# Performance work log

Measured on AMD Instinct MI355X. Metric: run time of the kernel, lower is better.

Reference implementation:

```python
import jax, jax.numpy as jnp
from jax import lax
import numpy as np

D_MODEL = 1024
BATCH = 16
SEQ = 4096
DEPTH = 4

A_WIDTH = D_MODEL
A_GROUPS = 8
A_GROUP_DIM = A_WIDTH // A_GROUPS
CHUNK = 128
B_WIDTH = D_MODEL
B_HEADS = 8
B_HEAD_DIM = B_WIDTH // B_HEADS
CONV_WIDTH = 4
LRU_C = 8.0
NORM_EPS = 1e-6
IN_WIDTH = 3 * A_WIDTH + 2 * B_WIDTH + 2 * D_MODEL


def rms_norm(x, g):
    xf = x.astype(jnp.float32)
    xf = xf * lax.rsqrt(jnp.mean(xf * xf, axis=-1, keepdims=True) + NORM_EPS)
    return (xf * g.astype(jnp.float32)).astype(x.dtype)


def spatial_gating(u, v, v_g, w_s, b_s):
    bsz, seq, _ = v.shape
    v = rms_norm(jax.nn.gelu(v), v_g)
    v = v.reshape(bsz, seq // CHUNK, CHUNK, A_GROUPS, A_GROUP_DIM)
    causal = jnp.tril(jnp.ones((CHUNK, CHUNK), dtype=w_s.dtype))
    sv = jnp.einsum('gts,bnsgc->bntgc', w_s * causal, v) + jnp.transpose(b_s)[None, None, :, :, None]
    return jax.nn.gelu(u) * sv.reshape(bsz, seq, A_WIDTH)


def linear_scan_combine(c1, c2):
    a1, b1 = c1
    a2, b2 = c2
    return a1 * a2, a2 * b1 + b2


def rg_lru_branch(xb, conv_w, conv_b, w_r, b_r, w_i, b_i, lam):
    bsz, seq, _ = xb.shape
    xp = jnp.pad(xb, ((0, 0), (CONV_WIDTH - 1, 0), (0, 0)))
    xc = conv_b + sum(xp[:, k:k + seq] * conv_w[k] for k in range(CONV_WIDTH))
    xg = xc.reshape(bsz, seq, B_HEADS, B_HEAD_DIM)
    r = jax.nn.sigmoid(jnp.einsum('bshi,hij->bshj', xg, w_r).reshape(bsz, seq, B_WIDTH) + b_r)
    i = jax.nn.sigmoid(jnp.einsum('bshi,hij->bshj', xg, w_i).reshape(bsz, seq, B_WIDTH) + b_i)
    log_a = -LRU_C * jax.nn.softplus(-lam.astype(jnp.float32)) * r.astype(jnp.float32)
    a = jnp.exp(log_a)
    gated_x = jnp.sqrt(-jnp.expm1(2.0 * log_a)) * (i * xc).astype(jnp.float32)
    _, h = lax.associative_scan(linear_scan_combine, (a, gated_x), axis=1)
    return h.astype(xb.dtype)


def setup_inputs(seed: int = 0) -> dict:
    key = jax.random.key(seed)
    ks = jax.random.split(key, 18)

    def nrm(k, shape, scale):
        return scale * jax.random.normal(k, shape, jnp.float32)

    a_init = jax.random.uniform(ks[13], (DEPTH, B_WIDTH), jnp.float32, 0.9, 0.999) ** (1.0 / LRU_C)
    return {
        'x': nrm(ks[0], (BATCH, SEQ, D_MODEL), 1.0),
        'norm_g': 1.0 + nrm(ks[1], (DEPTH, D_MODEL), 0.02),
        'w_in': nrm(ks[2], (DEPTH, D_MODEL, IN_WIDTH), D_MODEL ** -0.5),
        'b_merge': nrm(ks[3], (DEPTH, 2, D_MODEL), 0.1),
        'v_norm_g': 1.0 + nrm(ks[4], (DEPTH, A_WIDTH), 0.02),
        'w_spatial': nrm(ks[5], (DEPTH, A_GROUPS, CHUNK, CHUNK), 0.5 * CHUNK ** -0.5),
        'b_spatial': 1.0 + nrm(ks[6], (DEPTH, A_GROUPS, CHUNK), 0.02),
        'conv_w': nrm(ks[7], (DEPTH, CONV_WIDTH, B_WIDTH), CONV_WIDTH ** -0.5),
        'conv_b': nrm(ks[8], (DEPTH, B_WIDTH), 0.02),
        'w_rgate': nrm(ks[9], (DEPTH, B_HEADS, B_HEAD_DIM, B_HEAD_DIM), B_HEAD_DIM ** -0.5),
        'b_rgate': nrm(ks[10], (DEPTH, B_WIDTH), 0.02),
        'w_igate': nrm(ks[11], (DEPTH, B_HEADS, B_HEAD_DIM, B_HEAD_DIM), B_HEAD_DIM ** -0.5),
        'b_igate': nrm(ks[12], (DEPTH, B_WIDTH), 0.02),
        'lru_lambda': jnp.log(a_init) - jnp.log1p(-a_init),
        'w_proj_a': nrm(ks[14], (DEPTH, A_WIDTH, D_MODEL), A_WIDTH ** -0.5),
        'w_proj_b': nrm(ks[15], (DEPTH, B_WIDTH, D_MODEL), B_WIDTH ** -0.5),
        'w_out': nrm(ks[16], (DEPTH, D_MODEL, D_MODEL), D_MODEL ** -0.5),
        'final_g': 1.0 + nrm(ks[17], (D_MODEL,), 0.02),
    }


def reference(x, norm_g, w_in, b_merge, v_norm_g, w_spatial, b_spatial, conv_w, conv_b,
              w_rgate, b_rgate, w_igate, b_igate, lru_lambda, w_proj_a, w_proj_b, w_out, final_g):
    sizes = (A_WIDTH, A_WIDTH, A_WIDTH, B_WIDTH, B_WIDTH, D_MODEL, D_MODEL)
    cuts = [int(c) for c in np.cumsum(sizes)[:-1]]
    for l in range(DEPTH):
        h = rms_norm(x, norm_g[l])
        proj = jnp.einsum('bsd,de->bse', h, w_in[l])
        u, v, z_a, x_b, z_b, g_a, g_b = jnp.split(proj, cuts, axis=-1)
        y_a = spatial_gating(u, v, v_norm_g[l], w_spatial[l], b_spatial[l]) * jax.nn.silu(z_a)
        y_b = rg_lru_branch(x_b, conv_w[l], conv_b[l], w_rgate[l], b_rgate[l],
                            w_igate[l], b_igate[l], lru_lambda[l]) * jax.nn.silu(z_b)
        merged = (jax.nn.sigmoid(g_a + b_merge[l, 0]) * (y_a @ w_proj_a[l])
                  + jax.nn.sigmoid(g_b + b_merge[l, 1]) * (y_b @ w_proj_b[l]))
        x = x + merged @ w_out[l]
    return rms_norm(x, final_g)
```

## Files before the change

kernel.hip:

```cpp
#include <hip/hip_runtime.h>
#include <hip/hip_cooperative_groups.h>
#include <cstdio>
namespace cg = cooperative_groups;

#define LAS __attribute__((address_space(3)))
typedef unsigned short bf16_t;
typedef short bf16x8 __attribute__((ext_vector_type(8)));
typedef float f32x4 __attribute__((ext_vector_type(4)));
typedef unsigned u32x4 __attribute__((ext_vector_type(4)));
typedef unsigned u32x2 __attribute__((ext_vector_type(2)));
typedef float f32x2 __attribute__((ext_vector_type(2)));

constexpr int DM = 1024, NBATCH = 16, SEQ = 4096, MTOT = NBATCH * SEQ, DEPTH = 4, NIN = 7168;
constexpr int NGRP = 2, MG = MTOT / NGRP, BG = NBATCH / NGRP;
constexpr int LSEG = 128, NSEG = SEQ / LSEG;
constexpr int NBITEM = BG * 8 * NSEG, NAITEM = (MG / 128) * 8;
constexpr float EPS = 1e-6f;
constexpr int LDS_BYTES = 142848 + 16;

constexpr size_t WS_WIN = 0;
constexpr size_t WS_WP = WS_WIN + (size_t)DEPTH * NIN * DM * 2;
constexpr size_t WS_WO = WS_WP + (size_t)DEPTH * DM * 2048 * 2;
constexpr size_t WS_WSB = WS_WO + (size_t)DEPTH * DM * DM * 2;
constexpr size_t WS_WRT = WS_WSB + (size_t)DEPTH * 8 * 128 * 128 * 2;
// ... 108 lines not shown
            PG8_LDA(At, 1, 1); PG8_STAGE(PG8_SB(1, 0), b3, voffB); PG8_STAGE(PG8_SB(1, 1), b3 + hstep, voffB); PG8_STAGE(PG8_SA(1, 0), a3, voffA);
            PG8_WAIT_V(8); PG8_WAIT_L(0); PG8_BAR; PG8_MMA(1, 0, At, B0); PG8_MMA(1, 1, At, B1); PG8_BAR; PG8_SCHED;
        }
        if (wr == 0) PG8_BAR;
        E(acc, cur, wr, wc, fr, fq, est, est_pm);
        if (!has_next) break;
#pragma unroll
        for (int a = 0; a < 2; ++a)
#pragma unroll
            for (int b = 0; b < 2; ++b)
#pragma unroll
                for (int m = 0; m < 4; ++m)
#pragma unroll
                    for (int n = 0; n < 2; ++n) acc[a][b][m][n] = (f32x4){0.f, 0.f, 0.f, 0.f};
        cur = nxt; cA = nA; cB = nB; ++ui;
        if (wr == 1) PG8_BAR;
    }
    PG8_WAIT_V(0);
    PG8_BAR;
#undef PG8_SA
#undef PG8_SB
#undef PG8_STAGE
#undef PG8_LDA
#undef PG8_LDB
#undef PG8_MMA
#undef PG8_WAIT_V
#undef PG8_WAIT_L
#undef PG8_BAR
#undef PG8_SCHED
}
}

struct Epi1 {
    static constexpr bool HAS_MID = false;
    bf16_t* proj; const float* ssqx; float* ssqv; const float* bm;
    __device__ __forceinline__ void mid(f32x4 (&)[2][2][4][2], const pg8::Unit&, int, int, int, int) const {}
    __device__ __forceinline__ void operator()(const f32x4 (&acc)[2][2][4][2], const pg8::Unit& u, int wr, int wc, int fr, int fq, float (&est)[8], int& est_pm) const {
        const int pn = u.pn; const bool uz = pn < 8, gg = pn >= 20;
        const int seg = uz ? 0 : (pn < 12 ? 1 : (gg ? 5 : (pn >> 2)));
        const int colt = uz ? pn * 128 : (gg ? (pn - 20) * 128 : (pn & 3) * 256);
        bf16_t* base = proj + (size_t)seg * MG * DM;
        const int row0 = u.pm * 256 + wr * 64 + fr, colw = wc * 32 + 8 * fq;
        const float G1c = -2.3022082f, G3c = -2.3022082f * 0.044715f, S1c = -1.4426950409f;
        const float c1_0 = (seg <= 1) ? G1c : S1c, c3_0 = (seg <= 1) ? G3c : 0.f;
        const float c1_1 = (seg == 1) ? G1c : S1c, c3_1 = (seg == 1) ? G3c : 0.f;
        const bool numx = (seg <= 4), raw = (seg == 3);
        float cb[2][8];
#pragma unroll
        for (int bj = 0; bj < 2; ++bj)
#pragma unroll
            for (int j = 0; j < 8; ++j) cb[bj][j] = gg ? -1.4426950409f * bm[bj * DM + colt + colw + j] : 0.f;
        if (u.pm != est_pm) {
            est_pm = u.pm;
            f32x4 pp[2][4];
#pragma unroll
            for (int ai = 0; ai < 2; ++ai)
#pragma unroll
                for (int m = 0; m < 4; ++m) pp[ai][m] = *(const f32x4*)(ssqx + (size_t)(row0 + ai * 128 + m * 16) * 16 + fq * 4);
#pragma unroll
            for (int ai = 0; ai < 2; ++ai)
#pragma unroll
                for (int m = 0; m < 4; ++m) { float s = (pp[ai][m][0] + pp[ai][m][1]) + (pp[ai][m][2] + pp[ai][m][3]); s += shfl_idx_(s, (fq * 16 + fr) ^ 16); s += shfl_idx_(s, (fq * 16 + fr) ^ 32);
                    est[ai * 4 + m] = __builtin_amdgcn_rsqf(s * (1.0f / DM) + EPS); }
        }
#pragma unroll
        for (int ai = 0; ai < 2; ++ai)
#pragma unroll
            for (int m = 0; m < 4; ++m) {
                const int row = row0 + ai * 128 + m * 16;
                const float rstd = est[ai * 4 + m];
                float sq = 0.f;
                float v[2][8];
#pragma unroll
                for (int bj = 0; bj < 2; ++bj) {
                    const float c1 = bj ? c1_1 : c1_0, c3 = bj ? c3_1 : c3_0;
#pragma unroll
                    for (int n = 0; n < 2; ++n)
#pragma unroll
                        for (int j = 0; j < 4; ++j) v[bj][n * 4 + j] = acc[ai][bj][m][n][j] * rstd;
                    if (!raw) {
#pragma unroll
                        for (int j = 0; j < 8; ++j) { const float x = v[bj][j]; const float arg = x * (c1 + c3 * x * x) + cb[bj][j]; const float r = fast_rcp(1.0f + fast_exp2(arg)); v[bj][j] = numx ? x * r : r; }
                    }
                    if (seg == 1) {
#pragma unroll
                        for (int j = 0; j < 8; ++j) sq += v[bj][j] * v[bj][j];
                    }
                }
                if (uz) {
                    u32x4 w; w.x = cvt_pk_bf16(v[0][0] * v[1][0], v[0][1] * v[1][1]); w.y = cvt_pk_bf16(v[0][2] * v[1][2], v[0][3] * v[1][3]);
                    w.z = cvt_pk_bf16(v[0][4] * v[1][4], v[0][5] * v[1][5]); w.w = cvt_pk_bf16(v[0][6] * v[1][6], v[0][7] * v[1][7]);
                    *(u32x4*)(base + (size_t)row * DM + colt + colw) = w;
                } else if (gg) {
                    float q[8];
#pragma unroll
                    for (int j = 0; j < 8; ++j) q[j] = v[0][j] * fast_rcp(fmaxf(v[1][j], 1e-30f));
                    u32x4 w; w.x = cvt_pk_bf16(q[0], q[1]); w.y = cvt_pk_bf16(q[2], q[3]); w.z = cvt_pk_bf16(q[4], q[5]); w.w = cvt_pk_bf16(q[6], q[7]);
                    *(u32x4*)(base + (size_t)row * DM + colt + colw) = w;
                    u32x4 w2; w2.x = cvt_pk_bf16(v[1][0], v[1][1]); w2.y = cvt_pk_bf16(v[1][2], v[1][3]); w2.z = cvt_pk_bf16(v[1][4], v[1][5]); w2.w = cvt_pk_bf16(v[1][6], v[1][7]);
                    *(u32x4*)(base + (size_t)MG * DM + (size_t)row * DM + colt + colw) = w2;
                } else {
#pragma unroll
                    for (int bj = 0; bj < 2; ++bj) {
                        u32x4 w; w.x = cvt_pk_bf16(v[bj][0], v[bj][1]); w.y = cvt_pk_bf16(v[bj][2], v[bj][3]); w.z = cvt_pk_bf16(v[bj][4], v[bj][5]); w.w = cvt_pk_bf16(v[bj][6], v[bj][7]);
                        *(u32x4*)(base + (size_t)row * DM + colt + bj * 128 + colw) = w;
                    }
                }
                if (seg == 1) { sq += shfl_idx_(sq, (fq * 16 + fr) ^ 16); sq += shfl_idx_(sq, (fq * 16 + fr) ^ 32); if (fq == 0) ssqv[(size_t)row * 16 + (pn & 3) * 4 + wc] = sq; }
            }
    }
};
struct Epi2 {
    static constexpr bool HAS_MID = true;
    const bf16_t* sa; const bf16_t* sb; bf16_t* mout;
    __device__ __forceinline__ void mid(f32x4 (&acc)[2][2][4][2], const pg8::Unit& u, int wr, int wc, int fr, int fq) const {
        int row0 = u.pm * 256 + wr * 64 + fr, col0 = u.pn * 256 + wc * 32 + 8 * fq;
        asm volatile("" : "+v"(row0), "+v"(col0));
#pragma unroll
        for (int ai = 0; ai < 2; ++ai) {
            u32x4 av[4][2];
#pragma unroll
            for (int m = 0; m < 4; ++m)
#pragma unroll
                for (int bj = 0; bj < 2; ++bj) av[m][bj] = *(const u32x4*)(sa + (size_t)(row0 + ai * 128 + m * 16) * DM + col0 + bj * 128);
#pragma unroll
            for (int m = 0; m < 4; ++m)
#pragma unroll
                for (int bj = 0; bj < 2; ++bj) {
#pragma unroll
                    for (int q = 0; q < 4; ++q) { acc[ai][bj][m][q >> 1][(q & 1) * 2] *= bf_lo(av[m][bj][q]); acc[ai][bj][m][q >> 1][(q & 1) * 2 + 1] *= bf_hi(av[m][bj][q]); }
                }
            asm volatile("" ::: "memory");
        }
    }
    __device__ __forceinline__ void operator()(const f32x4 (&acc)[2][2][4][2], const pg8::Unit& u, int wr, int wc, int fr, int fq, float (&)[8], int&) const {
        const int row0 = u.pm * 256 + wr * 64 + fr, col0 = u.pn * 256 + wc * 32 + 8 * fq;
        u32x4 bv[2][4][2];
#pragma unroll
        for (int ai = 0; ai < 2; ++ai)
#pragma unroll
            for (int m = 0; m < 4; ++m)
#pragma unroll
                for (int bj = 0; bj < 2; ++bj) bv[ai][m][bj] = *(const u32x4*)(sb + (size_t)(row0 + ai * 128 + m * 16) * DM + col0 + bj * 128);
#pragma unroll
        for (int ai = 0; ai < 2; ++ai)
#pragma unroll
            for (int m = 0; m < 4; ++m)
#pragma unroll
                for (int bj = 0; bj < 2; ++bj) {
                    const size_t off = (size_t)(row0 + ai * 128 + m * 16) * DM + col0 + bj * 128;
                    const u32x4 b = bv[ai][m][bj];
                    u32x4 w;
#pragma unroll
                    for (int q = 0; q < 4; ++q) w[q] = cvt_pk_bf16(acc[ai][bj][m][q >> 1][(q & 1) * 2] * bf_lo(b[q]), acc[ai][bj][m][q >> 1][(q & 1) * 2 + 1] * bf_hi(b[q]));
                    *(u32x4*)(mout + off) = w;
                }
    }
};
struct Epi3 {
    static constexpr bool HAS_MID = false;
    const float* xin_f; float* xout_f; bf16_t* xbf; float* ssqx;
    __device__ __forceinline__ void mid(f32x4 (&)[2][2][4][2], const pg8::Unit&, int, int, int, int) const {}
    __device__ __forceinline__ void operator()(const f32x4 (&acc)[2][2][4][2], const pg8::Unit& u, int wr, int wc, int fr, int fq, float (&)[8], int&) const {
        const int row0 = u.pm * 256 + wr * 64 + fr, col0 = u.pn * 256 + wc * 32 + 8 * fq;
#pragma unroll
        for (int ai = 0; ai < 2; ++ai) {
            f32x4 xv[4][2][2];
            if (xin_f) {
#pragma unroll
                for (int m = 0; m < 4; ++m)
#pragma unroll
                    for (int bj = 0; bj < 2; ++bj) { const size_t off = (size_t)(row0 + ai * 128 + m * 16) * DM + col0 + bj * 128; xv[m][bj][0] = *(const f32x4*)(xin_f + off); xv[m][bj][1] = *(const f32x4*)(xin_f + off + 4); }
            } else {
                u32x4 xb_[4][2];
#pragma unroll
                for (int m = 0; m < 4; ++m)
#pragma unroll
                    for (int bj = 0; bj < 2; ++bj) xb_[m][bj] = *(const u32x4*)(xbf + (size_t)(row0 + ai * 128 + m * 16) * DM + col0 + bj * 128);
#pragma unroll
                for (int m = 0; m < 4; ++m)
#pragma unroll
                    for (int bj = 0; bj < 2; ++bj) { const u32x4 w = xb_[m][bj];
                        xv[m][bj][0] = (f32x4){bf_lo(w.x), bf_hi(w.x), bf_lo(w.y), bf_hi(w.y)}; xv[m][bj][1] = (f32x4){bf_lo(w.z), bf_hi(w.z), bf_lo(w.w), bf_hi(w.w)}; }
            }
#pragma unroll
            for (int m = 0; m < 4; ++m) {
                const int row = row0 + ai * 128 + m * 16; float sq = 0.f;
#pragma unroll
                for (int bj = 0; bj < 2; ++bj) {
                    const size_t off = (size_t)row * DM + col0 + bj * 128;
                    const f32x4 x0 = xv[m][bj][0] + acc[ai][bj][m][0], x1 = xv[m][bj][1] + acc[ai][bj][m][1];
                    sq += (x0[0] * x0[0] + x0[1] * x0[1]) + (x0[2] * x0[2] + x0[3] * x0[3]) + (x1[0] * x1[0] + x1[1] * x1[1]) + (x1[2] * x1[2] + x1[3] * x1[3]);
                    if (xout_f) { *(f32x4*)(xout_f + off) = x0; *(f32x4*)(xout_f + off + 4) = x1; }
                    else { u32x4 w; w.x = cvt_pk_bf16(x0[0], x0[1]); w.y = cvt_pk_bf16(x0[2], x0[3]); w.z = cvt_pk_bf16(x1[0], x1[1]); w.w = cvt_pk_bf16(x1[2], x1[3]); *(u32x4*)(xbf + off) = w; }
                }
                sq += shfl_idx_(sq, (fq * 16 + fr) ^ 16); sq += shfl_idx_(sq, (fq * 16 + fr) ^ 32);
                if (fq == 0) ssqx[(size_t)row * 16 + u.pn * 4 + wc] = sq;
            }
            asm volatile("" ::: "memory");
        }
    }
};

struct TrJob { const float* src; const float* scale; bf16_t* dst; int C, ldd, coff, r0, c0; };
__device__ __forceinline__ TrJob tr_decode(const Params& p, int t) {
    unsigned char* ws = p.ws;
    const int l = t / 2624; int q = t % 2624; TrJob j;
    if (q < 1792) { j.src = p.w_in + (size_t)l * DM * NIN; j.C = NIN; j.scale = p.norm_g + l * DM; j.ldd = DM; j.coff = 0; j.r0 = (q / 112) * 64; j.c0 = (q % 112) * 64;
        const int n = j.c0; int d0 = n;
        if (n < 1024) d0 = (n >> 7) * 256 + (n & 127); else if (n < 2048) d0 = 2048 + (n - 1024); else if (n < 3072) d0 = ((n - 2048) >> 7) * 256 + 128 + ((n - 2048) & 127);
        else if (n >= 6144) d0 = 5120 + ((n - 6144) >> 7) * 256 + 128 + ((n - 6144) & 127); else if (n >= 5120) d0 = 5120 + ((n - 5120) >> 7) * 256 + ((n - 5120) & 127);
        j.dst = (bf16_t*)(ws + WS_WIN) + (size_t)l * NIN * DM + (ptrdiff_t)(d0 - j.c0) * DM; return j; }
    q -= 1792; j.scale = nullptr;
    if (q < 256) { j.src = p.w_proj_a + (size_t)l * DM * DM; j.C = DM; j.dst = (bf16_t*)(ws + WS_WP) + (size_t)l * DM * 2048; j.ldd = 2048; j.coff = 0; j.r0 = (q / 16) * 64; j.c0 = (q % 16) * 64; return j; }
    q -= 256;
    if (q < 256) { j.src = p.w_proj_b + (size_t)l * DM * DM; j.C = DM; j.dst = (bf16_t*)(ws + WS_WP) + (size_t)l * DM * 2048; j.ldd = 2048; j.coff = 1024; j.r0 = (q / 16) * 64; j.c0 = (q % 16) * 64; return j; }
    q -= 256;
    if (q < 256) { j.src = p.w_out + (size_t)l * DM * DM; j.C = DM; j.dst = (bf16_t*)(ws + WS_WO) + (size_t)l * DM * DM; j.ldd = DM; j.coff = 0; j.r0 = (q / 16) * 64; j.c0 = (q % 16) * 64; return j; }
    q -= 256;
    const bool ig = q >= 32; if (ig) q -= 32;
    const int h = q >> 2, tt = q & 3;
    j.src = (ig ? p.w_igate : p.w_rgate) + ((size_t)l * 8 + h) * 16384; j.C = 128; j.dst = (bf16_t*)(ws + (ig ? WS_WIT : WS_WRT)) + ((size_t)l * 8 + h) * 16384; j.ldd = 128; j.coff = 0; j.r0 = (tt >> 1) * 64; j.c0 = (tt & 1) * 64;
    return j;
}

__device__ void phase_prep(const Params& p, LAS unsigned char* lds, int wid_s) {
    int tid_ = wid_s * 64 + lane_id_(); asm volatile("" : "+v"(tid_));
    const int tid = tid_, G = gridDim.x;
    unsigned char* ws = p.ws;
    LAS float* tile = (LAS float*)lds;
    {
        const int NT = DEPTH * 2624;
        const int lr = tid >> 4, c4 = (tid & 15) * 4;
        int t = blockIdx.x;
        TrJob job; f32x4 v0, v1; float s0 = 1.f, s1 = 1.f;
        if (t < NT) { job = tr_decode(p, t);
            v0 = *(const f32x4*)(job.src + (size_t)(job.r0 + lr) * job.C + job.c0 + c4); v1 = *(const f32x4*)(job.src + (size_t)(job.r0 + 32 + lr) * job.C + job.c0 + c4);
            if (job.scale) { s0 = job.scale[job.r0 + lr]; s1 = job.scale[job.r0 + 32 + lr]; } }
        for (; t < NT; t += G) {
            TrJob nxt = job; f32x4 n0 = v0, n1 = v1; float ns0 = 1.f, ns1 = 1.f;
            if (t + G < NT) { nxt = tr_decode(p, t + G);
                n0 = *(const f32x4*)(nxt.src + (size_t)(nxt.r0 + lr) * nxt.C + nxt.c0 + c4); n1 = *(const f32x4*)(nxt.src + (size_t)(nxt.r0 + 32 + lr) * nxt.C + nxt.c0 + c4);
                if (nxt.scale) { ns0 = nxt.scale[nxt.r0 + lr]; ns1 = nxt.scale[nxt.r0 + 32 + lr]; } }
            tile[(c4 + 0) * 65 + lr] = v0[0] * s0; tile[(c4 + 1) * 65 + lr] = v0[1] * s0; tile[(c4 + 2) * 65 + lr] = v0[2] * s0; tile[(c4 + 3) * 65 + lr] = v0[3] * s0;
            tile[(c4 + 0) * 65 + 32 + lr] = v1[0] * s1; tile[(c4 + 1) * 65 + 32 + lr] = v1[1] * s1; tile[(c4 + 2) * 65 + 32 + lr] = v1[2] * s1; tile[(c4 + 3) * 65 + 32 + lr] = v1[3] * s1;
            __syncthreads();
            const int c = tid >> 3, r8 = (tid & 7) * 8;
            float f[8];
#pragma unroll
            for (int j = 0; j < 8; ++j) f[j] = tile[c * 65 + r8 + j];
            u32x4 w; w.x = cvt_pk_bf16(f[0], f[1]); w.y = cvt_pk_bf16(f[2], f[3]); w.z = cvt_pk_bf16(f[4], f[5]); w.w = cvt_pk_bf16(f[6], f[7]);
            *(u32x4*)(job.dst + (size_t)(job.c0 + c) * job.ldd + job.coff + job.r0 + r8) = w;
            __syncthreads();
            job = nxt; v0 = n0; v1 = n1; s0 = ns0; s1 = ns1;
        }
    }
    for (int e = blockIdx.x * 512 + tid; e < DEPTH * 8 * 128 * 128 / 8; e += G * 512) {
        const int s8 = (e & 15) * 8, t = (e >> 4) & 127;
        const f32x4 a = *(const f32x4*)(p.w_spatial + (size_t)e * 8), b = *(const f32x4*)(p.w_spatial + (size_t)e * 8 + 4);
        float f[8] = {a[0], a[1], a[2], a[3], b[0], b[1], b[2], b[3]};
#pragma unroll
        for (int j = 0; j < 8; ++j) f[j] = (s8 + j <= t) ? f[j] : 0.f;
        u32x4 w; w.x = cvt_pk_bf16(f[0], f[1]); w.y = cvt_pk_bf16(f[2], f[3]); w.z = cvt_pk_bf16(f[4], f[5]); w.w = cvt_pk_bf16(f[6], f[7]);
        *(u32x4*)((bf16_t*)(ws + WS_WSB) + (size_t)e * 8) = w;
    }
    {
        const int wave = tid >> 6, lane = tid & 63;
        bf16_t* xbf = (bf16_t*)(ws + WS_XBF); float* ssqx = (float*)(ws + WS_SSQX);
        for (int row = (blockIdx.x * 8 + wave) * 2; row < MTOT; row += G * 16) {
            f32x4 v[2][4];
#pragma unroll
            for (int r = 0; r < 2; ++r)
#pragma unroll
                for (int i = 0; i < 4; ++i) v[r][i] = *(const f32x4*)(p.x + (size_t)(row + r) * DM + i * 256 + lane * 4);
#pragma unroll
            for (int r = 0; r < 2; ++r) {
                float sq = 0.f;
#pragma unroll
                for (int i = 0; i < 4; ++i) {
                    sq += (v[r][i][0] * v[r][i][0] + v[r][i][1] * v[r][i][1]) + (v[r][i][2] * v[r][i][2] + v[r][i][3] * v[r][i][3]);
                    u32x2 w; w.x = cvt_pk_bf16(v[r][i][0], v[r][i][1]); w.y = cvt_pk_bf16(v[r][i][2], v[r][i][3]);
                    *(u32x2*)(xbf + (size_t)(row + r) * DM + i * 256 + lane * 4) = w;
                }
#pragma unroll
                for (int d = 1; d < 64; d <<= 1) sq += shfl_idx_(sq, lane ^ d);
                if (lane < 16) ssqx[(size_t)(row + r) * 16 + lane] = (lane == 0) ? sq : 0.f;
            }
        }
    }
    for (int e = blockIdx.x * 512 + tid; e < NBITEM * 8; e += G * 512) ((unsigned*)(ws + WS_FLG))[e] = 0u;
}

__device__ __forceinline__ void mixerA_phase(const Params& p, LAS unsigned char* lds, int l_in, int wid_s) {
    int tid_ = wid_s * 64 + lane_id_(); asm volatile("" : "+v"(tid_));
    int l = l_in; asm volatile("" : "+s"(l));
    const int tid = tid_, wid = tid >> 6, lane = tid & 63, fr = lane & 15, fq = lane >> 4;
    const int G = gridDim.x;
    unsigned char* ws = p.ws;
    const bf16_t* gu = (const bf16_t*)(ws + WS_PROJ); const bf16_t* gv = gu + (size_t)MG * DM;
    const float* ssqv = (const float*)(ws + WS_SSQV);
    bf16_t* ybuf = (bf16_t*)(ws + WS_Y);
    LAS bf16_t* sVT = (LAS bf16_t*)lds;
    const int tok = tid >> 2, cl = tid & 3;
    const int c0 = wid * 16;
    const int Ge = G & ~7;
    if ((int)blockIdx.x >= Ge) return;
    const int gi = blockIdx.x & 7;
    const int cch = gi * 128 + c0 + 4 * fq;
    bf16x8 wf[20]; f32x4 vg; float bs[8];
    {
        const bf16_t* wsb = (const bf16_t*)(ws + WS_WSB) + ((size_t)l * 8 + gi) * 16384;
        int n = 0;
#pragma unroll
        for (int i = 0; i < 8; ++i)
#pragma unroll
            for (int ks = 0; ks <= (i >> 1); ++ks) { wf[n] = *(const bf16x8*)(wsb + (16 * i + fr) * 128 + ks * 32 + 8 * fq); ++n; }
        vg = *(const f32x4*)(p.v_norm_g + l * DM + cch);
#pragma unroll
        for (int i = 0; i < 8; ++i) bs[i] = p.b_spatial[((size_t)l * 8 + gi) * 128 + 16 * i + fr];
    }
    u32x4 pv[4]; f32x4 pq[4];
#define A_LOAD(it_) do { const int rb_ = ((it_) >> 3) * 128, gi_ = (it_) & 7; \
        _Pragma("unroll") for (int i_ = 0; i_ < 4; ++i_) { pv[i_] = *(const u32x4*)(gv + (size_t)(rb_ + tok) * DM + gi_ * 128 + (4 * i_ + cl) * 8); pq[i_] = *(const f32x4*)(ssqv + (size_t)(rb_ + tok) * 16 + 4 * i_); } } while (0)
    int it = blockIdx.x;
    if (it < NAITEM) A_LOAD(it);
    for (; it < NAITEM; it += Ge) {
        const int chunk = it >> 3, rowbase = chunk * 128;
        u32x2 uu[8];
#pragma unroll
        for (int i = 0; i < 8; ++i) uu[i] = *(const u32x2*)(gu + (size_t)(rowbase + 16 * i + fr) * DM + cch);
        __syncthreads();
        {
            const f32x4 a = pq[0], b = pq[1], c = pq[2], d = pq[3];
            const float ssum = ((a[0] + a[1]) + (a[2] + a[3])) + ((b[0] + b[1]) + (b[2] + b[3])) + ((c[0] + c[1]) + (c[2] + c[3])) + ((d[0] + d[1]) + (d[2] + d[3]));
            const float rs = __builtin_amdgcn_rsqf(ssum * (1.0f / DM) + EPS);
#pragma unroll
            for (int i = 0; i < 4; ++i) {
                const int c8 = 4 * i + cl;
#pragma unroll
                for (int k = 0; k < 4; ++k) {
                    const unsigned pk = cvt_pk_bf16(bf_lo(pv[i][k]) * rs, bf_hi(pv[i][k]) * rs);
                    sVT[(c8 * 8 + 2 * k) * 136 + tok] = (bf16_t)(pk & 0xffffu);
                    sVT[(c8 * 8 + 2 * k + 1) * 136 + tok] = (bf16_t)(pk >> 16);
                }
            }
        }
        __syncthreads();
        if (it + Ge < NAITEM) A_LOAD(it + Ge);
        bf16x8 vf[4];
#pragma unroll
        for (int ks = 0; ks < 4; ++ks) vf[ks] = *(const LAS bf16x8*)(sVT + (c0 + fr) * 136 + ks * 32 + 8 * fq);
        int n = 0;
#pragma unroll
        for (int i = 0; i < 8; ++i) {
            f32x4 acc = (f32x4){0.f, 0.f, 0.f, 0.f};
#pragma unroll
            for (int ks = 0; ks <= (i >> 1); ++ks) { acc = __builtin_amdgcn_mfma_f32_16x16x32_bf16(vf[ks], wf[n], acc, 0, 0, 0); ++n; }
            const int t = 16 * i + fr;
            const float y0 = bf_lo(uu[i].x) * (vg[0] * acc[0] + bs[i]), y1 = bf_hi(uu[i].x) * (vg[1] * acc[1] + bs[i]);
            const float y2 = bf_lo(uu[i].y) * (vg[2] * acc[2] + bs[i]), y3 = bf_hi(uu[i].y) * (vg[3] * acc[3] + bs[i]);
            u32x2 o; o.x = cvt_pk_bf16(y0, y1); o.y = cvt_pk_bf16(y2, y3);
            *(u32x2*)(ybuf + (size_t)(rowbase + t) * 2048 + cch) = o;
        }
    }
#undef A_LOAD
}

#define DPP_SHR(v, ident, d) __uint_as_float((unsigned)__builtin_amdgcn_update_dpp((int)__float_as_uint(ident), (int)__float_as_uint(v), 0x110 + (d), 0xf, 0xf, false))

constexpr int LSB = 256, NSB = SEQ / LSB, XB_OFF1 = LSB * 136 * 2, CW_OFF = 2 * XB_OFF1, AGG_OFF = CW_OFF + 2560, XBAR_LDS_OFF = AGG_OFF + 1024;
__device__ __forceinline__ void mixerB_phase(const Params& p, LAS unsigned char* lds, int l_in, int wid_s) {
    int tid_ = wid_s * 64 + lane_id_(); asm volatile("" : "+v"(tid_));
    int l = l_in; asm volatile("" : "+s"(l));
    const int tid = tid_, wid = __builtin_amdgcn_readfirstlane(tid >> 6), lane = tid & 63, fr = lane & 15, fq = lane >> 4;
    const int G = gridDim.x;
    unsigned char* ws = p.ws;
    const bf16_t* xb = (const bf16_t*)(ws + WS_PROJ) + (size_t)3 * MG * DM; const bf16_t* zb = (const bf16_t*)(ws + WS_PROJ) + (size_t)4 * MG * DM;
    bf16_t* ybuf = (bf16_t*)(ws + WS_Y);
    LAS float* sCW = (LAS float*)(lds + CW_OFF);
    LAS float* sAgg = (LAS float*)(lds + AGG_OFF);
    const int c8 = (tid & 15) * 8, t8 = (tid >> 4) * 8;
    const int chh = wid & 1, tq = wid >> 1;
    for (int task = blockIdx.x; task < BG * 8 * 4; task += G) {
        const int bh = task & (BG * 8 - 1), cq = task / (BG * 8), bl = bh >> 3, h = bh & 7;
        const int j0 = cq * 32 + chh * 16, chl = h * 128 + j0 + 4 * fq;
        __syncthreads();
        for (int e = tid; e < 640; e += 512) { const int k = e >> 7, c = e & 127; sCW[e] = (k < 4) ? p.conv_w[((size_t)l * 4 + k) * DM + h * 128 + c] : p.conv_b[(size_t)l * DM + h * 128 + c]; }
        bf16x8 wrf[4], wif[4]; f32x4 br, bi, nsp;
        {
            const bf16_t* wr_ = (const bf16_t*)(ws + WS_WRT) + ((size_t)l * 8 + h) * 16384 + (j0 + fr) * 128 + 8 * fq;
            const bf16_t* wi_ = (const bf16_t*)(ws + WS_WIT) + ((size_t)l * 8 + h) * 16384 + (j0 + fr) * 128 + 8 * fq;
#pragma unroll
            for (int ks = 0; ks < 4; ++ks) { wrf[ks] = *(const bf16x8*)(wr_ + ks * 32); wif[ks] = *(const bf16x8*)(wi_ + ks * 32); }
            br = *(const f32x4*)(p.b_rgate + (size_t)l * DM + chl); bi = *(const f32x4*)(p.b_igate + (size_t)l * DM + chl);
            const f32x4 lam = *(const f32x4*)(p.lru_lambda + (size_t)l * DM + chl);
#pragma unroll
            for (int r = 0; r < 4; ++r) { const float z = -lam[r]; nsp[r] = -8.0f * (fmaxf(z, 0.f) + log1pf(expf(-fabsf(z)))); }
        }
        u32x4 xr[11];
#define XB_LOAD(seg_) do { const int rb_ = bl * SEQ + (seg_) * LSB, ch_ = h * 128 + c8; \
        _Pragma("unroll") for (int r_ = 0; r_ < 11; ++r_) { const int t_ = t8 - 3 + r_; xr[r_] = (u32x4){0u, 0u, 0u, 0u}; \
            if (t_ >= 0 || (seg_) > 0) xr[r_] = *(const u32x4*)(xb + (size_t)(rb_ + t_) * DM + ch_); } } while (0)
        XB_LOAD(0);
        float S[4] = {0.f, 0.f, 0.f, 0.f};
        __syncthreads();
        for (int seg = 0; seg < NSB; ++seg) {
            const int rowbase = bl * SEQ + seg * LSB;
            LAS bf16_t* sXb = (LAS bf16_t*)(lds + (seg & 1) * XB_OFF1);
            {
                f32x2 cw2[5][4];
#pragma unroll
                for (int k = 0; k < 5; ++k) { const f32x4 a = *(const LAS f32x4*)(sCW + k * 128 + c8), b = *(const LAS f32x4*)(sCW + k * 128 + c8 + 4);
                    cw2[k][0] = (f32x2){a[0], a[1]}; cw2[k][1] = (f32x2){a[2], a[3]}; cw2[k][2] = (f32x2){b[0], b[1]}; cw2[k][3] = (f32x2){b[2], b[3]}; }
                f32x2 ur[11][4];
#pragma unroll
                for (int r = 0; r < 3; ++r)
#pragma unroll
                    for (int k = 0; k < 4; ++k) ur[r][k] = (f32x2){bf_lo(xr[r][k]), bf_hi(xr[r][k])};
#pragma unroll
                for (int tt = 0; tt < 8; ++tt) {
#pragma unroll
                    for (int k = 0; k < 4; ++k) ur[tt + 3][k] = (f32x2){bf_lo(xr[tt + 3][k]), bf_hi(xr[tt + 3][k])};
                    f32x2 o2[4];
#pragma unroll
                    for (int k = 0; k < 4; ++k) o2[k] = cw2[4][k] + cw2[0][k] * ur[tt][k] + cw2[1][k] * ur[tt + 1][k] + cw2[2][k] * ur[tt + 2][k] + cw2[3][k] * ur[tt + 3][k];
                    u32x4 w; w.x = cvt_pk_bf16(o2[0].x, o2[0].y); w.y = cvt_pk_bf16(o2[1].x, o2[1].y); w.z = cvt_pk_bf16(o2[2].x, o2[2].y); w.w = cvt_pk_bf16(o2[3].x, o2[3].y);
                    *(LAS u32x4*)(sXb + (t8 + tt) * 136 + c8) = w;
                }
            }
            __syncthreads();
            if (seg + 1 < NSB) XB_LOAD(seg + 1);
            u32x2 zz[4];
#pragma unroll
            for (int tt = 0; tt < 4; ++tt) zz[tt] = *(const u32x2*)(zb + (size_t)(rowbase + 64 * tq + 16 * tt + fr) * DM + chl);
            float Pt[4][4], Ht[4][4];
            float Pc[4] = {1.f, 1.f, 1.f, 1.f}, Hc[4] = {0.f, 0.f, 0.f, 0.f};
            f32x4 aRa[4], aIa[4]; u32x2 xcwa[4];
#pragma unroll
            for (int tt = 0; tt < 4; ++tt) {
                const int trow = 64 * tq + 16 * tt + fr;
                aRa[tt] = (f32x4){0.f, 0.f, 0.f, 0.f}; aIa[tt] = (f32x4){0.f, 0.f, 0.f, 0.f};
#pragma unroll
                for (int ks = 0; ks < 4; ++ks) {
                    const bf16x8 xf = *(const LAS bf16x8*)(sXb + trow * 136 + ks * 32 + 8 * fq);
                    aRa[tt] = __builtin_amdgcn_mfma_f32_16x16x32_bf16(wrf[ks], xf, aRa[tt], 0, 0, 0);
                    aIa[tt] = __builtin_amdgcn_mfma_f32_16x16x32_bf16(wif[ks], xf, aIa[tt], 0, 0, 0);
                }
                xcwa[tt] = *(const LAS u32x2*)(sXb + trow * 136 + j0 + 4 * fq);
            }
            __builtin_amdgcn_sched_barrier(0);
#pragma unroll
            for (int tt = 0; tt < 4; ++tt) {
                const f32x4 aR = aRa[tt], aI = aIa[tt];
                const u32x2 xcw = xcwa[tt];
                const f32x4 xc = (f32x4){bf_lo(xcw.x), bf_hi(xcw.x), bf_lo(xcw.y), bf_hi(xcw.y)};
                float Av[4], Bw[4];
#pragma unroll
                for (int pp = 0; pp < 2; ++pp) {
                    const f32x2 zr = ((f32x2){aR[2 * pp], aR[2 * pp + 1]} + (f32x2){br[2 * pp], br[2 * pp + 1]}) * -1.4426950409f;
                    const f32x2 zi = ((f32x2){aI[2 * pp], aI[2 * pp + 1]} + (f32x2){bi[2 * pp], bi[2 * pp + 1]}) * -1.4426950409f;
                    f32x2 er, ei; er.x = fast_exp2(zr.x); er.y = fast_exp2(zr.y); ei.x = fast_exp2(zi.x); ei.y = fast_exp2(zi.y);
                    const f32x2 dr = er + 1.0f, di = ei + 1.0f;
                    f32x2 rg, ig; rg.x = fast_rcp(dr.x); rg.y = fast_rcp(dr.y); ig.x = fast_rcp(di.x); ig.y = fast_rcp(di.y);
                    const f32x2 la = (f32x2){nsp[2 * pp], nsp[2 * pp + 1]} * rg;
                    const f32x2 la2 = la * 1.4426950409f;
                    f32x2 a; a.x = fast_exp2(la2.x); a.y = fast_exp2(la2.y);
                    const f32x2 x2 = la * 2.0f;
                    const f32x2 em = x2 * (x2 * (x2 * (x2 * (x2 * (x2 * 0.0013888889f + 0.0083333338f) + 0.041666668f) + 0.16666667f) + 0.5f) + 1.0f);
                    const f32x2 ga = a * a * -1.0f + 1.0f;
                    f32x2 g2; g2.x = (x2.x > -0.25f) ? -em.x : ga.x; g2.y = (x2.y > -0.25f) ? -em.y : ga.y;
                    f32x2 sq; sq.x = __builtin_amdgcn_sqrtf(fmaxf(g2.x, 0.f)); sq.y = __builtin_amdgcn_sqrtf(fmaxf(g2.y, 0.f));
                    const f32x2 bv = sq * (ig * (f32x2){xc[2 * pp], xc[2 * pp + 1]});
                    Av[2 * pp] = a.x; Av[2 * pp + 1] = a.y; Bw[2 * pp] = bv.x; Bw[2 * pp + 1] = bv.y;
                }
#define SCAN_STEP(d) asm volatile("s_nop 1\n" \
                    "v_fmac_f32_dpp %0, %0, %4 row_shr:" #d " row_mask:0xf bank_mask:0xf\n v_fmac_f32_dpp %1, %1, %5 row_shr:" #d " row_mask:0xf bank_mask:0xf\n" \
                    "v_fmac_f32_dpp %2, %2, %6 row_shr:" #d " row_mask:0xf bank_mask:0xf\n v_fmac_f32_dpp %3, %3, %7 row_shr:" #d " row_mask:0xf bank_mask:0xf\n" \
                    "v_mul_f32_dpp %4, %4, %4 row_shr:" #d " row_mask:0xf bank_mask:0xf\n v_mul_f32_dpp %5, %5, %5 row_shr:" #d " row_mask:0xf bank_mask:0xf\n" \
                    "v_mul_f32_dpp %6, %6, %6 row_shr:" #d " row_mask:0xf bank_mask:0xf\n v_mul_f32_dpp %7, %7, %7 row_shr:" #d " row_mask:0xf bank_mask:0xf" \
                    : "+v"(Bw[0]), "+v"(Bw[1]), "+v"(Bw[2]), "+v"(Bw[3]), "+v"(Av[0]), "+v"(Av[1]), "+v"(Av[2]), "+v"(Av[3]))
                SCAN_STEP(1); SCAN_STEP(2); SCAN_STEP(4); SCAN_STEP(8);
#undef SCAN_STEP
#pragma unroll
                for (int r = 0; r < 4; ++r) {
                    const float A = Av[r], Bv = Bw[r];
                    const float P = A * Pc[r], H = A * Hc[r] + Bv;
                    Pt[tt][r] = P; Ht[tt][r] = H;
                    Pc[r] = shfl_idx_(P, lane | 15); Hc[r] = shfl_idx_(H, lane | 15);
                }
            }
            if (fr == 0) {
                LAS float* q = sAgg + ((tq * 2 + chh) * 16 + 4 * fq) * 2;
                *(LAS f32x4*)q = (f32x4){Pc[0], Hc[0], Pc[1], Hc[1]}; *(LAS f32x4*)(q + 4) = (f32x4){Pc[2], Hc[2], Pc[3], Hc[3]};
            }
            __syncthreads();
            float carry[4] = {S[0], S[1], S[2], S[3]};
#pragma unroll
            for (int qd = 0; qd < 4; ++qd) {
                const LAS float* q = sAgg + ((qd * 2 + chh) * 16 + 4 * fq) * 2;
                const f32x4 a0 = *(const LAS f32x4*)q, a1 = *(const LAS f32x4*)(q + 4);
                if (qd == tq) { carry[0] = S[0]; carry[1] = S[1]; carry[2] = S[2]; carry[3] = S[3]; }
                S[0] = a0[0] * S[0] + a0[1]; S[1] = a0[2] * S[1] + a0[3]; S[2] = a1[0] * S[2] + a1[1]; S[3] = a1[2] * S[3] + a1[3];
            }
#pragma unroll
            for (int tt = 0; tt < 4; ++tt) {
                const int t = 64 * tq + 16 * tt + fr;
                const float y0 = (Ht[tt][0] + Pt[tt][0] * carry[0]) * bf_lo(zz[tt].x), y1 = (Ht[tt][1] + Pt[tt][1] * carry[1]) * bf_hi(zz[tt].x);
                const float y2 = (Ht[tt][2] + Pt[tt][2] * carry[2]) * bf_lo(zz[tt].y), y3 = (Ht[tt][3] + Pt[tt][3] * carry[3]) * bf_hi(zz[tt].y);
                u32x2 ov; ov.x = cvt_pk_bf16(y0, y1); ov.y = cvt_pk_bf16(y2, y3);
                *(u32x2*)(ybuf + (size_t)(rowbase + t) * 2048 + 1024 + chl) = ov;
            }
        }
#undef XB_LOAD
    }
}

__device__ void phase_final(const Params& p, int wid_s) {
    int tid_ = wid_s * 64 + lane_id_(); asm volatile("" : "+v"(tid_));
    const int tid = tid_, wave = tid >> 6, lane = tid & 63, G = gridDim.x;
    const float* ssqx = (const float*)(p.ws + WS_SSQX);
    f32x4 gv[4];
#pragma unroll
    for (int i = 0; i < 4; ++i) gv[i] = *(const f32x4*)(p.final_g + i * 256 + lane * 4);
    for (int row = blockIdx.x * 8 + wave; row < MTOT; row += G * 8) {
        float s = (lane < 16) ? ssqx[(size_t)row * 16 + lane] : 0.f;
#pragma unroll
        for (int d = 1; d < 16; d <<= 1) s += shfl_idx_(s, lane ^ d);
        s = shfl_idx_(s, lane & 0);
        const float rstd = __builtin_amdgcn_rsqf(s * (1.0f / DM) + EPS);
        float* xr = p.out + (size_t)row * DM; const bf16_t* xb = (const bf16_t*)(p.ws + WS_XBF) + (size_t)row * DM;
        u32x2 w[4];
#pragma unroll
        for (int i = 0; i < 4; ++i) w[i] = *(const u32x2*)(xb + i * 256 + lane * 4);
#pragma unroll
        for (int i = 0; i < 4; ++i) { f32x4 v = (f32x4){bf_lo(w[i].x), bf_hi(w[i].x), bf_lo(w[i].y), bf_hi(w[i].y)}; v = v * rstd * gv[i]; *(f32x4*)(xr + i * 256 + lane * 4) = v; }
    }
}

#define XB_TMO      128
#define XB_XCNT(j)  (256  + 64 * (j))
#define XB_XSUB(j)  (1280 + 64 * (j))
#define XB_XGEN(j)  (2304 + 64 * (j))
#define XB_TOP      3328
#define XB_TOPGEN   3392
#define XCD_BAR_WORDS 3456
#define XB_SPIN_CAP (1u << 18)
__device__ __forceinline__ unsigned xb_ld(unsigned* p)              { return __hip_atomic_load(p, __ATOMIC_RELAXED, __HIP_MEMORY_SCOPE_AGENT); }
__device__ __forceinline__ unsigned xb_add(unsigned* p, unsigned v) { return __hip_atomic_fetch_add(p, v, __ATOMIC_RELAXED, __HIP_MEMORY_SCOPE_AGENT); }
__device__ __forceinline__ unsigned xb_xcc_id() { return (unsigned)__builtin_amdgcn_s_getreg((3 << 11) | 20) & 0xFu; }
#define XB_SPIN(cond, bar) do { unsigned _sp = 0; while (cond) { __builtin_amdgcn_s_sleep(1); \
    if ((++_sp & 255u) == 0u) { if (xb_ld(&(bar)[XB_TMO])) break; if (_sp > XB_SPIN_CAP) { atomicAdd(&(bar)[XB_TMO], 1u); break; } } } } while (0)
struct XcdBarrier { unsigned* bar; unsigned x; volatile LAS unsigned* st; };
__device__ __forceinline__ XcdBarrier xcd_barrier_post(unsigned* bar, volatile LAS unsigned* st, int wid_s) {
    XcdBarrier b; b.bar = bar; b.x = xb_xcc_id(); b.st = st;
    if (wid_s == 0 && lane_id_() == 0) (void)xb_add(&bar[XB_XCNT(b.x)], 1u);
    return b;
}
__device__ __forceinline__ void xcd_barrier_complete(unsigned* bar, unsigned x, unsigned& nloc, unsigned& nx) {
    const unsigned G = gridDim.x * gridDim.y * gridDim.z;
    unsigned sum, cnt, mine, sp = 0u;
    for (;;) {
        sum = 0u; cnt = 0u; mine = 0u;
#pragma unroll
        for (unsigned j = 0; j < 16; ++j) { const unsigned c = xb_ld(&bar[XB_XCNT(j)]); sum += c; cnt += (c > 0u) ? 1u : 0u; mine = (j == x) ? c : mine; }
        if (sum == G) break;
        __builtin_amdgcn_s_sleep(1);
        if ((++sp & 255u) == 0u) { if (xb_ld(&bar[XB_TMO])) break; if (sp > XB_SPIN_CAP) { atomicAdd(&bar[XB_TMO], 1u); break; } }
    }
    nloc = mine > 0u ? mine : 1u; nx = cnt > 0u ? cnt : 1u;
}
__device__ __forceinline__ void xcd_barrier(const XcdBarrier& b, int wid_s) {
    asm volatile("s_waitcnt vmcnt(0)" ::: "memory");
    __syncthreads();
    if (wid_s == 0 && lane_id_() == 0) {
        unsigned* bar = b.bar;
        __builtin_amdgcn_s_waitcnt(0);
        unsigned nloc = b.st[0], nx = b.st[1];
        if (nloc == 0u) { xcd_barrier_complete(bar, b.x, nloc, nx); b.st[0] = nloc; b.st[1] = nx; }
        const unsigned old = xb_add(&bar[XB_XSUB(b.x)], 1u);
        const unsigned gen = old / nloc;
        if (old + 1u == (gen + 1u) * nloc) {
            __builtin_amdgcn_fence(__ATOMIC_RELEASE, "agent");
            asm volatile("s_waitcnt vmcnt(0)" ::: "memory");
            const unsigned og = xb_add(&bar[XB_TOP], 1u);
            const unsigned tg = og / nx;
            if (og + 1u == (tg + 1u) * nx) xb_add(&bar[XB_TOPGEN], 1u);
            else XB_SPIN(xb_ld(&bar[XB_TOPGEN]) == tg, bar);
            __builtin_amdgcn_fence(__ATOMIC_ACQUIRE, "agent");
            xb_add(&bar[XB_XGEN(b.x)], 1u);
            asm volatile("s_waitcnt vmcnt(0)" ::: "memory");
        } else {
            XB_SPIN(xb_ld(&bar[XB_XGEN(b.x)]) == gen, bar);
            __builtin_amdgcn_fence(__ATOMIC_ACQUIRE, "agent");
            asm volatile("s_waitcnt vmcnt(0)" ::: "memory");
        }
    }
    __syncthreads();
}

__global__ void __launch_bounds__(512, 2) mega_fwd(Params p) {
    extern __shared__ __attribute__((aligned(16))) unsigned char lds_raw[];
    LAS unsigned char* lds = (LAS unsigned char*)lds_raw;
    cg::grid_group grid = cg::this_grid();
    unsigned char* ws = p.ws;
    const int G = gridDim.x;
    const int wid_s = __builtin_amdgcn_readfirstlane((int)threadIdx.x >> 6);
    if (threadIdx.x < 4) ((LAS unsigned*)(lds + XBAR_LDS_OFF))[threadIdx.x] = 0u;
    __syncthreads();
    const XcdBarrier xbar = xcd_barrier_post((unsigned*)(ws + WS_BAR), (volatile LAS unsigned*)(lds + XBAR_LDS_OFF), wid_s);

#ifndef PM
#define PM 0xff
#endif
    if (PM & 1) phase_prep(p, lds, wid_s);
    grid.sync();

    for (int l = 0; l < DEPTH; ++l) {
        for (int grp = 0; grp < NGRP; ++grp) {
            const size_t r0 = (size_t)grp * MG;
            if (PM & 2) {
                pg8::Gemm g{(const bf16_t*)(ws + WS_XBF) + r0 * DM, (const bf16_t*)(ws + WS_WIN) + (size_t)l * NIN * DM, MG, NIN, DM};
                pg8::StaticOrder S; S.init(MG, NIN, G, (int)blockIdx.x);
                Epi1 E{(bf16_t*)(ws + WS_PROJ), (const float*)(ws + WS_SSQX) + r0 * 16, (float*)(ws + WS_SSQV), p.b_merge + (size_t)l * 2 * DM};
                pg8::gemm_phase<Epi1>(lds, g, S, E, wid_s);
#ifdef REPG1
                pg8::gemm_phase<Epi1>(lds, g, S, E, wid_s);
#endif
            }
            xcd_barrier(xbar, wid_s);
            if (PM & 4) {
                const unsigned epoch = (unsigned)(l * NGRP + grp + 1);
#ifndef REPB
#define REPB 1
#define REPA 1
#endif
                for (int rep = 0; rep < REPB; ++rep)
                mixerB_phase(p, lds, l, wid_s);
                for (int rep = 0; rep < REPA; ++rep)
                mixerA_phase(p, lds, l, wid_s);
                __syncthreads();
            }
            xcd_barrier(xbar, wid_s);
            if (PM & 8) {
                pg8::Gemm g{(const bf16_t*)(ws + WS_Y), (const bf16_t*)(ws + WS_WP) + (size_t)l * DM * 2048, MG, DM, 2048};
                pg8::StaticOrder S; S.init(MG, DM, G, (int)blockIdx.x);
                Epi2 E{(const bf16_t*)(ws + WS_PROJ) + (size_t)5 * MG * DM, (const bf16_t*)(ws + WS_PROJ) + (size_t)6 * MG * DM, (bf16_t*)(ws + WS_MB)};
                pg8::gemm_phase<Epi2>(lds, g, S, E, wid_s);
#ifdef REPG2
                pg8::gemm_phase<Epi2>(lds, g, S, E, wid_s);
#endif
            }
            xcd_barrier(xbar, wid_s);
            if (PM & 16) {
                pg8::Gemm g{(const bf16_t*)(ws + WS_MB), (const bf16_t*)(ws + WS_WO) + (size_t)l * DM * DM, MG, DM, DM};
                pg8::StaticOrder S; S.init(MG, DM, G, (int)blockIdx.x);
                Epi3 E{l == 0 ? p.x + r0 * DM : nullptr, nullptr, (bf16_t*)(ws + WS_XBF) + r0 * DM, (float*)(ws + WS_SSQX) + r0 * 16};
                pg8::gemm_phase<Epi3>(lds, g, S, E, wid_s);
            }
            if (NGRP == 1) xcd_barrier(xbar, wid_s);
        }
    }
    xcd_barrier(xbar, wid_s);
    if (PM & 32) phase_final(p, wid_s);
}

// ... 26 lines not shown
```

Measured before the change: 7.453 ms.

## Retile mixer-A causal MFMA work across waves with balanced row-block pairing

Re-partitions the spatial-gating MFMA work so each wave covers 32 channels and half of the output row blocks, pairing blocks (0,3,4,7) and (1,2,5,6) so each half does an equal amount of causal-triangle work. Each weight fragment now feeds two MFMAs and per-wave weight registers halve, while u loads and y stores widen to 16-byte vectors. The cost is a more complex channel-to-lane mapping on the LDS reads and two accumulators per step.

```diff
diff --git a/kernel.hip b/kernel.hip
--- a/kernel.hip
+++ b/kernel.hip
@@ -434,22 +434,23 @@
     bf16_t* ybuf = (bf16_t*)(ws + WS_Y);
     LAS bf16_t* sVT = (LAS bf16_t*)lds;
     const int tok = tid >> 2, cl = tid & 3;
-    const int c0 = wid * 16;
+    const int cb32 = (wid & 3) * 32, th = wid >> 2;
     const int Ge = G & ~7;
     if ((int)blockIdx.x >= Ge) return;
     const int gi = blockIdx.x & 7;
-    const int cch = gi * 128 + c0 + 4 * fq;
-    bf16x8 wf[20]; f32x4 vg; float bs[8];
+    const int cch = gi * 128 + cb32 + 8 * fq;
+    bf16x8 wf[10]; f32x4 vg0, vg1; float bs[4];
     {
         const bf16_t* wsb = (const bf16_t*)(ws + WS_WSB) + ((size_t)l * 8 + gi) * 16384;
         int n = 0;
 #pragma unroll
-        for (int i = 0; i < 8; ++i)
-#pragma unroll
-            for (int ks = 0; ks <= (i >> 1); ++ks) { wf[n] = *(const bf16x8*)(wsb + (16 * i + fr) * 128 + ks * 32 + 8 * fq); ++n; }
-        vg = *(const f32x4*)(p.v_norm_g + l * DM + cch);
-#pragma unroll
-        for (int i = 0; i < 8; ++i) bs[i] = p.b_spatial[((size_t)l * 8 + gi) * 128 + 16 * i + fr];
+        for (int j = 0; j < 4; ++j) {
+            const int i = th ? ((j == 0) ? 1 : (j == 1) ? 2 : (j == 2) ? 5 : 6) : ((j == 0) ? 0 : (j == 1) ? 3 : (j == 2) ? 4 : 7);
+#pragma unroll
+            for (int ks = 0; ks <= j; ++ks) { wf[n] = *(const bf16x8*)(wsb + (16 * i + fr) * 128 + ks * 32 + 8 * fq); ++n; }
+            bs[j] = p.b_spatial[((size_t)l * 8 + gi) * 128 + 16 * i + fr];
+        }
+        vg0 = *(const f32x4*)(p.v_norm_g + l * DM + cch); vg1 = *(const f32x4*)(p.v_norm_g + l * DM + cch + 4);
     }
     u32x4 pv[4]; f32x4 pq[4];
 #define A_LOAD(it_) do { const int rb_ = ((it_) >> 3) * 128, gi_ = (it_) & 7; \
@@ -458,9 +459,10 @@
     if (it < NAITEM) A_LOAD(it);
     for (; it < NAITEM; it += Ge) {
         const int chunk = it >> 3, rowbase = chunk * 128;
-        u32x2 uu[8];
-#pragma unroll
-        for (int i = 0; i < 8; ++i) uu[i] = *(const u32x2*)(gu + (size_t)(rowbase + 16 * i + fr) * DM + cch);
+        u32x4 uu[4];
+#pragma unroll
+        for (int j = 0; j < 4; ++j) { const int i = th ? ((j == 0) ? 1 : (j == 1) ? 2 : (j == 2) ? 5 : 6) : ((j == 0) ? 0 : (j == 1) ? 3 : (j == 2) ? 4 : 7);
+            uu[j] = *(const u32x4*)(gu + (size_t)(rowbase + 16 * i + fr) * DM + cch); }
         __syncthreads();
         {
             const f32x4 a = pq[0], b = pq[1], c = pq[2], d = pq[3];
@@ -479,20 +481,26 @@
         }
         __syncthreads();
         if (it + Ge < NAITEM) A_LOAD(it + Ge);
-        bf16x8 vf[4];
-#pragma unroll
-        for (int ks = 0; ks < 4; ++ks) vf[ks] = *(const LAS bf16x8*)(sVT + (c0 + fr) * 136 + ks * 32 + 8 * fq);
+        bf16x8 vf[2][4];
+#pragma unroll
+        for (int n2 = 0; n2 < 2; ++n2)
+#pragma unroll
+            for (int ks = 0; ks < 4; ++ks) vf[n2][ks] = *(const LAS bf16x8*)(sVT + (cb32 + 8 * (fr >> 2) + 4 * n2 + (fr & 3)) * 136 + ks * 32 + 8 * fq);
         int n = 0;
 #pragma unroll
-        for (int i = 0; i < 8; ++i) {
-            f32x4 acc = (f32x4){0.f, 0.f, 0.f, 0.f};
-#pragma unroll
-            for (int ks = 0; ks <= (i >> 1); ++ks) { acc = __builtin_amdgcn_mfma_f32_16x16x32_bf16(vf[ks], wf[n], acc, 0, 0, 0); ++n; }
+        for (int j = 0; j < 4; ++j) {
+            const int i = th ? ((j == 0) ? 1 : (j == 1) ? 2 : (j == 2) ? 5 : 6) : ((j == 0) ? 0 : (j == 1) ? 3 : (j == 2) ? 4 : 7);
+            f32x4 acc0 = (f32x4){0.f, 0.f, 0.f, 0.f}, acc1 = (f32x4){0.f, 0.f, 0.f, 0.f};
+#pragma unroll
+            for (int ks = 0; ks <= j; ++ks) { acc0 = __builtin_amdgcn_mfma_f32_16x16x32_bf16(vf[0][ks], wf[n], acc0, 0, 0, 0); acc1 = __builtin_amdgcn_mfma_f32_16x16x32_bf16(vf[1][ks], wf[n], acc1, 0, 0, 0); ++n; }
             const int t = 16 * i + fr;
-            const float y0 = bf_lo(uu[i].x) * (vg[0] * acc[0] + bs[i]), y1 = bf_hi(uu[i].x) * (vg[1] * acc[1] + bs[i]);
-            const float y2 = bf_lo(uu[i].y) * (vg[2] * acc[2] + bs[i]), y3 = bf_hi(uu[i].y) * (vg[3] * acc[3] + bs[i]);
-            u32x2 o; o.x = cvt_pk_bf16(y0, y1); o.y = cvt_pk_bf16(y2, y3);
-            *(u32x2*)(ybuf + (size_t)(rowbase + t) * 2048 + cch) = o;
+            const u32x4 w = uu[j];
+            const float y0 = bf_lo(w.x) * (vg0[0] * acc0[0] + bs[j]), y1 = bf_hi(w.x) * (vg0[1] * acc0[1] + bs[j]);
+            const float y2 = bf_lo(w.y) * (vg0[2] * acc0[2] + bs[j]), y3 = bf_hi(w.y) * (vg0[3] * acc0[3] + bs[j]);
+            const float y4 = bf_lo(w.z) * (vg1[0] * acc1[0] + bs[j]), y5 = bf_hi(w.z) * (vg1[1] * acc1[1] + bs[j]);
+            const float y6 = bf_lo(w.w) * (vg1[2] * acc1[2] + bs[j]), y7 = bf_hi(w.w) * (vg1[3] * acc1[3] + bs[j]);
+            u32x4 o; o.x = cvt_pk_bf16(y0, y1); o.y = cvt_pk_bf16(y2, y3); o.z = cvt_pk_bf16(y4, y5); o.w = cvt_pk_bf16(y6, y7);
+            *(u32x4*)(ybuf + (size_t)(rowbase + t) * 2048 + cch) = o;
         }
     }
 #undef A_LOAD
```

Result: no change. 7.424 ms (-0.4%).
